# Performance work log

Hardware: AMD Instinct MI355X
Metric: run time of the kernel (lower is better)

The kernel has to match this reference:

```python
import jax, jax.numpy as jnp
from jax import lax
import numpy as np


D_MODEL = 1024
BATCH = 8
SEQ = 8192
DEPTH = 1
DEC_BATCH = 8
DEC_SEQ = 2048

GRID_W = 64
PLE_DIM = 256
POOL_WIDTH = 1024
POOL_GROUPS = 4
POOL_GROUP_WIDTH = POOL_WIDTH // POOL_GROUPS
POOL_WINDOWS = (2, 4, 8, 16)
N_Q_HEADS = 16
N_KV_HEADS = 4
HEADS_PER_KV = N_Q_HEADS // N_KV_HEADS
HEAD_DIM = 64
Q_WIDTH = N_Q_HEADS * HEAD_DIM
KV_WIDTH = N_KV_HEADS * HEAD_DIM
ROPE_AXIS_DIM = HEAD_DIM // 2
ROPE_BASE = 10000.0
Q_BLOCK = 128
EPS = 1e-6
IN_SPLITS = (POOL_WIDTH, POOL_WIDTH, Q_WIDTH, KV_WIDTH, KV_WIDTH, Q_WIDTH, D_MODEL, D_MODEL)
IN_WIDTH = sum(IN_SPLITS)
SPLIT_POINTS = tuple(int(v) for v in np.cumsum(IN_SPLITS)[:-1])


def rms_norm(x, g):
    xf = x.astype(jnp.float32)
    y = xf * lax.rsqrt(jnp.mean(xf * xf, axis=-1, keepdims=True) + EPS)
    return (y * g.astype(jnp.float32)).astype(x.dtype)


def rope_1d(x, pos):
    dim = x.shape[-1]
    freqs = ROPE_BASE ** (-jnp.arange(0, dim, 2, dtype=jnp.float32) / dim)
    ang = pos[:, None] * freqs[None, :]
    cos = jnp.cos(ang)[None, :, None, :]
    sin = jnp.sin(ang)[None, :, None, :]
    xf = x.astype(jnp.float32)
    x1, x2 = xf[..., : dim // 2], xf[..., dim // 2:]
    out = jnp.concatenate([x1 * cos - x2 * sin, x2 * cos + x1 * sin], axis=-1)
    return out.astype(x.dtype)


def axial_rope(x, pos_row, pos_col):
    return jnp.concatenate([rope_1d(x[..., :ROPE_AXIS_DIM], pos_row),
                            rope_1d(x[..., ROPE_AXIS_DIM:], pos_col)], axis=-1)


def pool_mixer(u, pool_w, pool_scale):
    B, T, _ = u.shape
    uf = u.astype(jnp.float32)
    c = jnp.concatenate([jnp.zeros((B, 1, POOL_WIDTH), jnp.float32), jnp.cumsum(uf, axis=1)], axis=1)
    t = jnp.arange(T)
    groups = []
    for gi, w in enumerate(POOL_WINDOWS):
        sl = slice(gi * POOL_GROUP_WIDTH, (gi + 1) * POOL_GROUP_WIDTH)
        lo = jnp.clip(t - w // 2, 0, T)
        hi = jnp.clip(t + w - w // 2, 0, T)
        cnt = (hi - lo).astype(jnp.float32)
        cg = c[:, :, sl]
        mean = (cg[:, hi] - cg[:, lo]) / cnt[None, :, None]
        groups.append(mean - uf[..., sl])
    pooled = jnp.stack(groups, axis=2).astype(u.dtype)
    mixed = jnp.einsum('btgc,gcd->btgd', pooled, pool_w).reshape(B, T, POOL_WIDTH)
    return mixed * pool_scale


def block_attention(q, k, v):
    B, T, _, _ = q.shape
    n_blk = T // Q_BLOCK
    scale = HEAD_DIM ** -0.5
    qb = q.reshape(B, n_blk, Q_BLOCK, N_KV_HEADS, HEADS_PER_KV, HEAD_DIM)
    qb = jnp.moveaxis(qb, 1, 0)

    def one_block(qi):
        s = jnp.einsum('bqkgd,bskd->bkgqs', qi, k, preferred_element_type=jnp.float32) * scale
        p = jax.nn.softmax(s, axis=-1)
        return jnp.einsum('bkgqs,bskd->bqkgd', p.astype(v.dtype), v)

    o = lax.map(one_block, qb)
    return jnp.moveaxis(o, 0, 1).reshape(B, T, Q_WIDTH)


def encoder_layer(x, p_i, norm_pre, w_in, pool_w, pool_scale, w_branch_a, q_norm, k_norm,
                  w_branch_b, w_out, norm_post, ple_norm, w_ple_gate, w_ple_in):
    B, T, _ = x.shape
    rows = T // GRID_W
    pos_row = jnp.repeat(jnp.arange(rows, dtype=jnp.float32), GRID_W)
    pos_col = jnp.tile(jnp.arange(GRID_W, dtype=jnp.float32), rows)

    h = rms_norm(x, norm_pre)
    u = h @ w_in
    ua, za, q, k, v, zb, ma, mb = jnp.split(u, SPLIT_POINTS, axis=-1)

    a = pool_mixer(ua, pool_w, pool_scale) * jax.nn.silu(za)
    a = a @ w_branch_a

    q = rms_norm(q.reshape(B, T, N_Q_HEADS, HEAD_DIM), q_norm)
    k = rms_norm(k.reshape(B, T, N_KV_HEADS, HEAD_DIM), k_norm)
    v = v.reshape(B, T, N_KV_HEADS, HEAD_DIM)
    q = axial_rope(q, pos_row, pos_col)
    k = axial_rope(k, pos_row, pos_col)
    b = block_attention(q, k, v) * jax.nn.silu(zb)
    b = b @ w_branch_b

    merged = jax.nn.sigmoid(ma) * a + jax.nn.sigmoid(mb) * b
    x = x + rms_norm(merged @ w_out, norm_post)

    gate = jax.nn.sigmoid(rms_norm(x, ple_norm) @ w_ple_gate)
    return x + gate * (p_i @ w_ple_in)


def trunk(x, p, norm_pre, w_in, pool_w, pool_scale, w_branch_a, q_norm, k_norm,
          w_branch_b, w_out, norm_post, ple_norm, w_ple_gate, w_ple_in):
    for i in range(DEPTH):
        x = encoder_layer(x, p[i], norm_pre[i], w_in[i], pool_w[i], pool_scale[i], w_branch_a[i],
                          q_norm[i], k_norm[i], w_branch_b[i], w_out[i], norm_post[i],
                          ple_norm[i], w_ple_gate[i], w_ple_in[i])
    return x


def setup_inputs(seed: int = 0) -> dict:
    key = jax.random.key(seed)
    ks = jax.random.split(key, 20)
    f32 = jnp.float32

    def nrm(k, shape, scale=1.0):
        return jax.random.normal(k, shape, f32) * scale

    return {
        'x_prompt': nrm(ks[0], (BATCH, SEQ, D_MODEL)),
        'x_sample': nrm(ks[1], (DEC_BATCH, DEC_SEQ, D_MODEL)),
        'p_prompt': nrm(ks[2], (DEPTH, BATCH, SEQ, PLE_DIM)),
        'p_sample': nrm(ks[3], (DEPTH, DEC_BATCH, DEC_SEQ, PLE_DIM)),
        'norm_pre': 1.0 + nrm(ks[4], (DEPTH, D_MODEL), 0.05),
        'w_in': nrm(ks[5], (DEPTH, D_MODEL, IN_WIDTH), D_MODEL ** -0.5),
        'pool_w': nrm(ks[6], (DEPTH, POOL_GROUPS, POOL_GROUP_WIDTH, POOL_GROUP_WIDTH), POOL_GROUP_WIDTH ** -0.5),
        'pool_scale': 1.0 + nrm(ks[7], (DEPTH, POOL_WIDTH), 0.05),
        'w_branch_a': nrm(ks[8], (DEPTH, POOL_WIDTH, D_MODEL), POOL_WIDTH ** -0.5),
        'q_norm': 1.0 + nrm(ks[9], (DEPTH, HEAD_DIM), 0.05),
        'k_norm': 1.0 + nrm(ks[10], (DEPTH, HEAD_DIM), 0.05),
        'w_branch_b': nrm(ks[11], (DEPTH, Q_WIDTH, D_MODEL), Q_WIDTH ** -0.5),
        'w_out': nrm(ks[12], (DEPTH, D_MODEL, D_MODEL), D_MODEL ** -0.5),
        'norm_post': 1.0 + nrm(ks[13], (DEPTH, D_MODEL), 0.05),
        'ple_norm': 1.0 + nrm(ks[14], (DEPTH, D_MODEL), 0.05),
        'w_ple_gate': nrm(ks[15], (DEPTH, D_MODEL, D_MODEL), D_MODEL ** -0.5),
        'w_ple_in': nrm(ks[16], (DEPTH, PLE_DIM, D_MODEL), PLE_DIM ** -0.5),
    }


def reference(x_prompt, x_sample, p_prompt, p_sample, norm_pre, w_in, pool_w, pool_scale, w_branch_a,
              q_norm, k_norm, w_branch_b, w_out, norm_post, ple_norm, w_ple_gate, w_ple_in):
    y_prompt = trunk(x_prompt, p_prompt, norm_pre, w_in, pool_w, pool_scale, w_branch_a, q_norm, k_norm,
                     w_branch_b, w_out, norm_post, ple_norm, w_ple_gate, w_ple_in)
    y_sample = trunk(x_sample, p_sample, norm_pre, w_in, pool_w, pool_scale, w_branch_a, q_norm, k_norm,
                     w_branch_b, w_out, norm_post, ple_norm, w_ple_gate, w_ple_in)
    return (y_prompt, y_sample)
```

## Files before the change

### kernel.hip

```cpp
#include <hip/hip_runtime.h>
#include <hip/hip_cooperative_groups.h>
#include <hip/hip_bf16.h>
#include <cstdio>
#include <cstdint>
#include <cmath>
namespace cg = cooperative_groups;

namespace pg8 {
#define PG8_LAS __attribute__((address_space(3)))
typedef unsigned short bf16_t;
typedef short bf16x8 __attribute__((ext_vector_type(8)));
typedef float f32x4 __attribute__((ext_vector_type(4)));
typedef unsigned u32x4 __attribute__((ext_vector_type(4)));
constexpr int BM = 256, BK = 64, HALF = 128, HTB = HALF * BK * 2  , STAGE_BYTES = 8 * HTB, NXCD = 8, WGM = 8;

__host__ __device__ __forceinline__ int lds_byte(int r, int c) { const int st = (r >> 4) * 2 + (c >> 5), rr = r & 15, cc = c & 31, ob = rr * 64 + cc * 2; return st * 1024 + (ob ^ (((ob >> 9) & 1) << 5)); }
__host__ __device__ __forceinline__ void stage_rc(int b, int& R, int& C) { const int st = b / 1024, sb = b % 1024, swz = sb ^ (((sb >> 9) & 1) << 5); R = (st >> 1) * 16 + swz / 64; C = (st & 1) * 32 + (swz % 64) / 2; }
__host__ __device__ __forceinline__ int perm32(int rho) { const int n = rho >> 4, i = rho & 15; return 8 * (i >> 2) + 4 * n + (i & 3); }

struct Unit { int pm, pn; };
struct Gemm { const bf16_t* A; const bf16_t* A2; const bf16_t* Bt; int lda, ldb, K, K1; size_t a_pn_off; };

struct StaticOrder {
    int nM, nN, nwg, G, c;
// ... 17 lines not shown
__device__ __forceinline__ void unpack8(const u32x4& w, f32x4& v0, f32x4& v1) { v0 = (f32x4){bf_lo(w.x), bf_hi(w.x), bf_lo(w.y), bf_hi(w.y)}; v1 = (f32x4){bf_lo(w.z), bf_hi(w.z), bf_lo(w.w), bf_hi(w.w)}; }

struct EpiIn {
    static constexpr bool PERM = true, AFTER_DRAIN = false, MID = false;
    bf16_t *ua, *sza, *q, *k, *v, *szb, *ma, *mb;
    __device__ __forceinline__ void operator()(const f32x4 (&acc)[2][2][4][2], const Unit& u, int wr, int wc, int fr, int fq) const {
        const int pn = u.pn; bf16_t* base; int ldc = 1024, ct; bool act = false;
        if (pn < 4) { base = ua; ct = pn; }
        else if (pn < 8) { base = sza; ct = pn - 4; act = true; }
        else if (pn < 12) { base = q; ct = pn - 8; }
        else if (pn == 12) { base = k; ct = 0; ldc = 256; }
        else if (pn == 13) { base = v; ct = 0; ldc = 256; }
        else if (pn < 18) { base = szb; ct = pn - 14; act = true; }
        else if (pn < 22) { base = ma; ct = pn - 18; }
        else { base = mb; ct = pn - 22; }
        const int row0 = u.pm * BM + wr * 64 + fr, col0 = ct * BM + wc * 32 + 8 * fq;
#pragma unroll
        for (int ai = 0; ai < 2; ++ai)
#pragma unroll
            for (int m = 0; m < 4; ++m) { bf16_t* rowp = base + (size_t)(row0 + ai * HALF + m * 16) * ldc + col0;
#pragma unroll
                for (int bj = 0; bj < 2; ++bj) { f32x4 v0 = acc[ai][bj][m][0], v1 = acc[ai][bj][m][1];
                    if (act) {
#pragma unroll
                        for (int e = 0; e < 4; ++e) { v0[e] = fsilu(v0[e]); v1[e] = fsilu(v1[e]); } }
                    *(u32x4*)(rowp + bj * HALF) = pack8(v0, v1); } }
    }
};
struct EpiPlain {
    static constexpr bool PERM = true, AFTER_DRAIN = false, MID = false;
    bf16_t* O; int ldc;
    __device__ __forceinline__ void operator()(const f32x4 (&acc)[2][2][4][2], const Unit& u, int wr, int wc, int fr, int fq) const {
        const int row0 = u.pm * BM + wr * 64 + fr, col0 = u.pn * BM + wc * 32 + 8 * fq;
#pragma unroll
        for (int ai = 0; ai < 2; ++ai)
#pragma unroll
            for (int m = 0; m < 4; ++m) { bf16_t* rowp = O + (size_t)(row0 + ai * HALF + m * 16) * ldc + col0;
#pragma unroll
                for (int bj = 0; bj < 2; ++bj) *(u32x4*)(rowp + bj * HALF) = pack8(acc[ai][bj][m][0], acc[ai][bj][m][1]); }
    }
};
struct EpiPool {
    static constexpr bool PERM = true, AFTER_DRAIN = false, MID = false;
    bf16_t* O; const bf16_t* sza; const float* pscale;
    __device__ __forceinline__ void operator()(const f32x4 (&acc)[2][2][4][2], const Unit& u, int wr, int wc, int fr, int fq) const {
        const int row0 = u.pm * BM + wr * 64 + fr, col0 = u.pn * BM + wc * 32 + 8 * fq;
        f32x4 ps[2][2];
#pragma unroll
        for (int bj = 0; bj < 2; ++bj)
#pragma unroll
            for (int n = 0; n < 2; ++n) ps[bj][n] = *(const f32x4*)(pscale + col0 + bj * HALF + 4 * n);
#pragma unroll
        for (int ai = 0; ai < 2; ++ai)
#pragma unroll
            for (int m = 0; m < 4; ++m) { const size_t off = (size_t)(row0 + ai * HALF + m * 16) * 1024 + col0;
#pragma unroll
                for (int bj = 0; bj < 2; ++bj) { const u32x4 gw = *(const u32x4*)(sza + off + bj * HALF); f32x4 g0, g1; unpack8(gw, g0, g1);
                    const f32x4 v0 = acc[ai][bj][m][0] * ps[bj][0] * g0, v1 = acc[ai][bj][m][1] * ps[bj][1] * g1;
                    *(u32x4*)(O + off + bj * HALF) = pack8(v0, v1); } }
    }
};
struct EpiMerge {
    static constexpr bool PERM = true, AFTER_DRAIN = false, MID = true;
    bf16_t* O; const bf16_t* ma; const bf16_t* mb;
    __device__ __forceinline__ void mid(f32x4 (&acc)[2][2][4][2], const Unit& u, int wr, int wc, int fr, int fq) const {
        int row0 = u.pm * BM + wr * 64 + fr, col0 = u.pn * BM + wc * 32 + 8 * fq;
        asm volatile("" : "+v"(row0), "+v"(col0));
#pragma unroll
        for (int ai = 0; ai < 2; ++ai)
#pragma unroll
            for (int m = 0; m < 4; ++m) { const size_t off = (size_t)(row0 + ai * HALF + m * 16) * 1024 + col0;
#pragma unroll
                for (int bj = 0; bj < 2; ++bj) { const u32x4 aw = *(const u32x4*)(ma + off + bj * HALF), bw = *(const u32x4*)(mb + off + bj * HALF);
                    f32x4 a0, a1, b0, b1; unpack8(aw, a0, a1); unpack8(bw, b0, b1);
#pragma unroll
                    for (int e = 0; e < 4; ++e) {
                        const float ea0 = __builtin_amdgcn_exp2f(-1.4426950408889634f * a0[e]), ea1 = __builtin_amdgcn_exp2f(-1.4426950408889634f * a1[e]);
                        const float eb0 = __builtin_amdgcn_exp2f(-1.4426950408889634f * fmaxf(b0[e], -60.f)), eb1 = __builtin_amdgcn_exp2f(-1.4426950408889634f * fmaxf(b1[e], -60.f));
                        acc[ai][bj][m][0][e] *= (1.0f + eb0) * __builtin_amdgcn_rcpf(1.0f + ea0);
                        acc[ai][bj][m][1][e] *= (1.0f + eb1) * __builtin_amdgcn_rcpf(1.0f + ea1); } }
                asm volatile("" : "+v"(acc[ai][0][m][0]), "+v"(acc[ai][0][m][1]), "+v"(acc[ai][1][m][0]), "+v"(acc[ai][1][m][1]) :: "memory"); }
    }
    __device__ __forceinline__ void operator()(const f32x4 (&acc)[2][2][4][2], const Unit& u, int wr, int wc, int fr, int fq) const {
        const int row0 = u.pm * BM + wr * 64 + fr, col0 = u.pn * BM + wc * 32 + 8 * fq;
#pragma unroll
        for (int ai = 0; ai < 2; ++ai)
#pragma unroll
            for (int m = 0; m < 4; ++m) { const size_t off = (size_t)(row0 + ai * HALF + m * 16) * 1024 + col0;
#pragma unroll
                for (int bj = 0; bj < 2; ++bj) { const u32x4 bw = *(const u32x4*)(mb + off + bj * HALF); f32x4 b0, b1; unpack8(bw, b0, b1); f32x4 v0 = acc[ai][bj][m][0], v1 = acc[ai][bj][m][1];
#pragma unroll
                    for (int e = 0; e < 4; ++e) { v0[e] *= fsigmoid(fmaxf(b0[e], -60.f)); v1[e] *= fsigmoid(fmaxf(b1[e], -60.f)); }
                    *(u32x4*)(O + off + bj * HALF) = pack8(v0, v1); } }
    }
};
struct EpiFinal {
    static constexpr bool PERM = true, AFTER_DRAIN = false, MID = false;
    float* out; const bf16_t* pe;
    __device__ __forceinline__ void operator()(const f32x4 (&acc)[2][2][4][2], const Unit& u, int wr, int wc, int fr, int fq) const {
        const int row0 = u.pm * BM + wr * 64 + fr, col0 = u.pn * BM + wc * 32 + 8 * fq;
#pragma unroll
        for (int ai = 0; ai < 2; ++ai)
#pragma unroll
            for (int m = 0; m < 4; ++m) { const size_t off = (size_t)(row0 + ai * HALF + m * 16) * 1024 + col0;
#pragma unroll
                for (int bj = 0; bj < 2; ++bj) { const u32x4 pw = *(const u32x4*)(pe + off + bj * HALF); f32x4 p0, p1; unpack8(pw, p0, p1);
                    float* op = out + off + bj * HALF; const f32x4 x0 = *(const f32x4*)op, x1 = *(const f32x4*)(op + 4);
                    f32x4 g0 = acc[ai][bj][m][0], g1 = acc[ai][bj][m][1];
#pragma unroll
                    for (int e = 0; e < 4; ++e) { g0[e] = x0[e] + fsigmoid(g0[e]) * p0[e]; g1[e] = x1[e] + fsigmoid(g1[e]) * p1[e]; }
                    *(f32x4*)op = g0; *(f32x4*)(op + 4) = g1; } }
    }
};

template <class Epi, class Sched, bool ALIGN_EPI = false, bool SP2 = false>
__device__ __forceinline__ void gemm_phase(PG8_LAS unsigned char* lds, const Gemm g, const Sched& S, const Epi& E) {
    const int tid = threadIdx.x, wid = __builtin_amdgcn_readfirstlane(tid >> 6), lane = tid & 63, wr = wid >> 2, wc = wid & 3, fr = lane & 15, fq = lane >> 4;
    const int nt = g.K / BK, nth = g.K1 / BK;
    unsigned voffA[2], voffB[2];
#pragma unroll
    for (int i = 0; i < 2; ++i) { int R, C; stage_rc(tid * 16 + i * 8192, R, C); const int Rb = Epi::PERM ? ((R & ~31) + perm32(R & 31)) : R;
        voffA[i] = (unsigned)(R * g.lda + C) * 2u; voffB[i] = (unsigned)(Rb * g.ldb + C) * 2u; }
    const size_t kstep = (size_t)(BK * 2);
    const size_t hstepA = (size_t)HALF * g.lda * 2, hstepB = (size_t)HALF * g.ldb * 2;
    const size_t tstepA = 2 * hstepA, tstepB = 2 * hstepB;
    const unsigned ldsw = (unsigned)wid * 1024u;
    const int aoff = lds_byte(wr * 64 + fr, fq * 8), boff = lds_byte(wc * 32 + fr, fq * 8);
#define PG8_SA(b, h) (((b) * 2 + (h)) * HTB)
#define PG8_SB(b, h) ((4 + (b) * 2 + (h)) * HTB)
// ... 170 lines not shown
    asm volatile("s_waitcnt lgkmcnt(0)":::"memory");SBAR();
    #define PK(k) (bf16x8){lo[k][0],lo[k][1],lo[k][2],lo[k][3],hi[k][0],hi[k][1],hi[k][2],hi[k][3]}
    o[d0]=__builtin_amdgcn_mfma_f32_32x32x16_bf16(pa0,PK(0),o[d0],0,0,0);
    o[d0]=__builtin_amdgcn_mfma_f32_32x32x16_bf16(pa1,PK(1),o[d0],0,0,0);
    o[d0]=__builtin_amdgcn_mfma_f32_32x32x16_bf16(pa2,PK(2),o[d0],0,0,0);
    o[d0]=__builtin_amdgcn_mfma_f32_32x32x16_bf16(pa3,PK(3),o[d0],0,0,0);
    #undef PK
  }
}
#define ATTN_STORE16(p,v) (*(u32x4*)(p)=(v))
__device__ __forceinline__ float abf_lo(unsigned w){return __uint_as_float(w<<16);}
__device__ __forceinline__ float abf_hi(unsigned w){return __uint_as_float(w&0xffff0000u);}
__device__ __forceinline__ u32x4 mulgate(const u32x4&v,const u32x4&g){u32x4 r;
  r.x=cvtpk_s(abf_lo(v.x)*abf_lo(g.x),abf_hi(v.x)*abf_hi(g.x)); r.y=cvtpk_s(abf_lo(v.y)*abf_lo(g.y),abf_hi(v.y)*abf_hi(g.y));
  r.z=cvtpk_s(abf_lo(v.z)*abf_lo(g.z),abf_hi(v.z)*abf_hi(g.z)); r.w=cvtpk_s(abf_lo(v.w)*abf_lo(g.w),abf_hi(v.w)*abf_hi(g.w)); return r;}
template<int THRL> __device__ __forceinline__ void attn_unit(long qrow0,long kvrow0,int NT,int h,const bf16*Q,const bf16*__restrict__ K,const bf16*__restrict__ V,bf16*O,const bf16*__restrict__ Gt,char*shm){
  const int tid=threadIdx.x,lane=tid&63,r32=lane&31,hi=lane>>5; const int wid=__builtin_amdgcn_readfirstlane(tid>>6);
  const bf16*Qw=Q+(qrow0+wid*QBLK)*QP+h*D;
  const bf16*Kh=K+kvrow0*KP+(h>>2)*D,*Vh=V+kvrow0*KP+(h>>2)*D;
  const unsigned lds0=(unsigned)(uintptr_t)shm;
  float*wsf=(float*)(shm+LDS_WS)+wid*64;
  const bf16*ksrc=Kh+(long)lane*KP+wid*8;
  const bf16*vsrc=Vh+(long)(16*(wid&3)+(lane>>2))*KP+(wid>>2)*32+(lane&3)*8;
  const unsigned kdst=lds0+LDS_K+wid*1024, vdst=lds0+LDS_V+wid*1024;
  #define DMA_K(t,slot) glds16(ksrc+(long)(t)*KVBLK*KP,(unsigned)__builtin_amdgcn_readfirstlane(kdst+(slot)))
  #define DMA_V(t,slot) glds16(vsrc+(long)(t)*KVBLK*KP,(unsigned)__builtin_amdgcn_readfirstlane(vdst+(slot)))
  const int vb0=(int)(lds0+LDS_V)+((lane>>4)&1)*32+(lane&3)*8+(4*hi+((lane&15)>>2))*64;
  const char*Kbase=shm+LDS_K; bf16x8 kf[8];
  const lds_cptr shm3=(lds_cptr)shm; const lds_cptr kp0=shm3+LDS_K+hi*1024+r32*16; const lds_cptr vp0=shm3+LDS_V+((lane>>4)&1)*32+(lane&3)*8+(4*hi+((lane&15)>>2))*64;
  DMA_K(0,0);DMA_V(0,0);DMA_K(1,SLOTB);
  bf16x8 qr[4];
  #pragma unroll
  for(int d0=0;d0<4;++d0)qr[d0]=*reinterpret_cast<const bf16x8*>(&Qw[(long)r32*QP+d0*16+hi*8]);
  float mhat=0.f,l_reg=0.f;f32x16 o[2];o[0]=f32x16{};o[1]=f32x16{};f32x16 negm=f32x16{};asm volatile("":"+v"(negm));
  #define CMASK(P0,P1,t) do{}while(0)
  bool resc=false;
  #define START(P0,P1) do{ const float rm=rowmax(P0,P1); resc=false; \
    { const float dl=rm; mhat=fadd_s(mhat,dl); \
      _Pragma("unroll") for(int r=0;r<16;++r){P0[r]=fsub_s(P0[r],dl);P1[r]=fsub_s(P1[r],dl);} \
      _Pragma("unroll") for(int r=0;r<16;++r)negm[r]=-mhat; asm volatile("":"+v"(negm)); } \
    _Pragma("unroll") for(int r=0;r<16;++r)P0[r]=__builtin_amdgcn_exp2f(P0[r]); }while(0)
  #define RESC() do{ if(resc){ asm volatile("s_waitcnt lgkmcnt(0)":::"memory"); \
      _Pragma("unroll") for(int d_=0;d_<2;++d_) _Pragma("unroll") for(int r=0;r<16;++r)o[d_][r]*=wsf[crow(r,hi)]; } }while(0)
  f32x16 pA0,pA1,pB0,pB1;
  int sl_prev=0,sl_cur=0,sl_next=SLOTB;
  #define ROT() do{sl_prev=sl_cur;sl_cur=sl_next;sl_next=(sl_next==(NSLOT-1)*SLOTB)?0:sl_next+SLOTB;}while(0)
  DMA_K(2,2*SLOTB);
  WAIT_BAR(3);
// ... 107 lines not shown

constexpr int NWAVES = 8;
constexpr int D = 1024, TP = 8192, TS = 2048, NB = 8;
constexpr int MP = NB * TP, MS = NB * TS, M = MP + MS;
constexpr int INW = 6656, PLE = 256;
constexpr float EPS = 1e-6f;
#ifndef MK_N_LAUNCHES
#define MK_N_LAUNCHES 1
#endif
constexpr int N_LAUNCHES = MK_N_LAUNCHES;
constexpr int N_PHASES = 8;

constexpr size_t MiB = 1u << 20;
constexpr size_t WS_CTL = 0, CTL_ZERO_BYTES = 64 * 1024;
constexpr size_t WS_WIN = 2 * MiB;
constexpr size_t WS_WPOOL = 15 * MiB;
constexpr size_t WS_WAB = 16 * MiB;
constexpr size_t WS_WO = 20 * MiB;
constexpr size_t WS_WG = 22 * MiB;
constexpr size_t WS_WPLE = 24 * MiB;
constexpr size_t WS_PBF = 26 * MiB;
constexpr size_t WS_RA = 80 * MiB;
constexpr size_t WS_RB = 240 * MiB;
constexpr size_t WS_RC = 400 * MiB;
constexpr size_t WS_RD = 560 * MiB;
constexpr size_t WS_RE = 720 * MiB;
constexpr size_t WS_RK = 880 * MiB;
constexpr size_t WS_RV = 920 * MiB;
constexpr size_t WS_END = 960 * MiB;

constexpr int RING_BYTES = 131072;
constexpr int LDS_BYTES = 147456;
constexpr int MISC_OFF = RING_BYTES;

#define GAS __attribute__((address_space(1)))
#define LAS __attribute__((address_space(3)))
typedef unsigned short bf16;
typedef unsigned v4u __attribute__((ext_vector_type(4)));
typedef unsigned v2u __attribute__((ext_vector_type(2)));
typedef float f32x4 __attribute__((ext_vector_type(4)));
#define LDS_WAIT() asm volatile("s_waitcnt lgkmcnt(0)" ::: "memory")
#define VM_WAIT() asm volatile("s_waitcnt vmcnt(0)" ::: "memory")
__device__ __forceinline__ unsigned pk2(float lo, float hi) { return pg8::cvt_pk_bf16(lo, hi); }
__device__ __forceinline__ float blo(unsigned w) { return __uint_as_float(w << 16); }
__device__ __forceinline__ float bhi(unsigned w) { return __uint_as_float(w & 0xffff0000u); }

#define XB_TMO      128
#define XB_XCNT(j)  (256  + 64 * (j))
// ... 81 lines not shown
    const int c = lane & 7;
#pragma unroll
    for (int j = 0; j < 4; ++j) { const int n = (lane >> 3) + 8 * j; const LAS float* s = scr + (8 * c) * 33 + n;
        v4u o; o.x = pk2(s[0 * 33], s[1 * 33]); o.y = pk2(s[2 * 33], s[3 * 33]); o.z = pk2(s[4 * 33], s[5 * 33]); o.w = pk2(s[6 * 33], s[7 * 33]);
        *(GAS v4u*)(WT + (size_t)(row_off + n0 + n) * ldt + koff + k0 + 8 * c) = o; }
    LDS_WAIT(); asm volatile("" ::: "memory");
}
__device__ __forceinline__ const float* xrow_ptr(const Args& a, int m) { return m < MP ? a.x_p + (size_t)m * D : a.x_s + (size_t)(m - MP) * D; }

__device__ __forceinline__ void phase0(const Args& a, LAS unsigned char* lds, int vcu, int G) {
    int tid = threadIdx.x; asm volatile("" : "+v"(tid));
    const int lane = tid & 63, wave = __builtin_amdgcn_readfirstlane(tid >> 6);
    LAS float* scr = (LAS float*)(lds + wave * 16384);
    const int gw = vcu * NWAVES + wave, NGW = G * NWAVES;
    unsigned char* ws = a.ws;
    constexpr int I_IN = (D / 64) * (INW / 32), I_POOL = (256 / 64) * (256 / 32), I_SQ = (D / 64) * (D / 32), I_PLE = (PLE / 64) * (D / 32);
    constexpr int NITEMS = I_IN + 4 * I_POOL + 4 * I_SQ + I_PLE;
    for (int it = gw; it < NITEMS; it += NGW) {
        int r = it;
        if (r < I_IN) { p0_transpose_item(a.w_in, D, INW, (bf16*)(ws + WS_WIN), 0, D, 0, scr, r, lane); continue; } r -= I_IN;
        if (r < 4 * I_POOL) { const int g = r / I_POOL; p0_transpose_item(a.pool_w + (size_t)g * 65536, 256, 256, (bf16*)(ws + WS_WPOOL), g * 256, 256, 0, scr, r % I_POOL, lane); continue; } r -= 4 * I_POOL;
        if (r < I_SQ) { p0_transpose_item(a.w_a, D, D, (bf16*)(ws + WS_WAB), 0, 2048, 0, scr, r, lane); continue; } r -= I_SQ;
        if (r < I_SQ) { p0_transpose_item(a.w_b, D, D, (bf16*)(ws + WS_WAB), 0, 2048, 1024, scr, r, lane); continue; } r -= I_SQ;
        if (r < I_SQ) { p0_transpose_item(a.w_out, D, D, (bf16*)(ws + WS_WO), 0, D, 0, scr, r, lane); continue; } r -= I_SQ;
        if (r < I_SQ) { p0_transpose_item(a.w_gate, D, D, (bf16*)(ws + WS_WG), 0, D, 0, scr, r, lane); continue; } r -= I_SQ;
        p0_transpose_item(a.w_ple, PLE, D, (bf16*)(ws + WS_WPLE), 0, PLE, 0, scr, r, lane);
    }
    f32x4 gpre[4];
#pragma unroll
    for (int j = 0; j < 4; ++j) gpre[j] = ((const GAS f32x4*)a.norm_pre)[lane + 64 * j];
    bf16* H = (bf16*)(ws + WS_RA); bf16* PB = (bf16*)(ws + WS_PBF);
    for (int m = gw; m < M; m += NGW) {
        const GAS f32x4* xr = (const GAS f32x4*)xrow_ptr(a, m) + lane;
        f32x4 v[4]; float s = 0.f;
#pragma unroll
        for (int j = 0; j < 4; ++j) { v[j] = xr[64 * j]; s += (v[j].x * v[j].x + v[j].y * v[j].y) + (v[j].z * v[j].z + v[j].w * v[j].w); }
// ... 28 lines not shown
        const float pr = __shfl_xor(av[i], 1);
        const float freq = __builtin_amdgcn_exp2f(-(float)i * 0.83048202372184058696f);
        float rev = pos * freq * 0.15915494309189533577f; rev = __builtin_amdgcn_fractf(rev);
        const float sn = __builtin_amdgcn_sinf(rev), cs = __builtin_amdgcn_cosf(rev);
        o[i] = (av[i] * cs + sgn * pr * sn) * scale;
    }
    v4u r0, r1;
    r0.x = pk2(o[0], o[1]); r0.y = pk2(o[2], o[3]); r0.z = pk2(o[4], o[5]); r0.w = pk2(o[6], o[7]);
    r1.x = pk2(o[8], o[9]); r1.y = pk2(o[10], o[11]); r1.z = pk2(o[12], o[13]); r1.w = pk2(o[14], o[15]);
    ((GAS v4u*)ptr)[0] = r0; ((GAS v4u*)ptr)[1] = r1;
}
__device__ __forceinline__ int tok_of_row(int m) { return m < MP ? (m & (TP - 1)) : (m & (TS - 1)); }
__device__ __forceinline__ void phase2(const Args& a, int vcu, int G) {
    int tid = threadIdx.x; asm volatile("" : "+v"(tid));
    const int lane = tid & 63, wave = __builtin_amdgcn_readfirstlane(tid >> 6);
    unsigned char* ws = a.ws;
    bf16* Q = (bf16*)(ws + WS_RD); bf16* K = (bf16*)(ws + WS_RK);
    const int gw = vcu * NWAVES + wave, NGW = G * NWAVES;
    constexpr float C2 = 0.125f * 1.4426950408889634f;
    for (int m = gw; m < M; m += NGW) normrope16(Q + (size_t)m * D + lane * 16, tok_of_row(m), lane & 3, a.q_norm, C2);
    for (int m4 = gw; m4 < M / 4; m4 += NGW) { const int m = m4 * 4 + (lane >> 4); normrope16(K + (size_t)m * 256 + (lane & 15) * 16, tok_of_row(m), lane & 3, a.k_norm, 1.0f); }
    const bf16* UA = (const bf16*)(ws + WS_RB); bf16* PO = (bf16*)(ws + WS_RA);
    const int cc = tid & 31, rsub = tid >> 5;
    for (int it = vcu; it < (M / 64) * 4; it += G) {
        const int g = it & 3, rb = it >> 2, half = 1 << g;
#pragma unroll 1
        for (int rr = 0; rr < 4; ++rr) {
            const int m = rb * 64 + rr * 16 + rsub;
            const int T = m < MP ? TP : TS, s0 = m < MP ? (m & ~(TP - 1)) : (m & ~(TS - 1)), t = m - s0;
            const int lo = max(t - half, 0), hi = min(t + half, T);
            float acc[8];
#pragma unroll
            for (int e = 0; e < 8; ++e) acc[e] = 0.f;
            const bf16* colp = UA + (size_t)s0 * D + g * 256 + cc * 8;
#pragma unroll 1
            for (int s = lo; s < hi; ++s) { const v4u w = *(const GAS v4u*)(colp + (size_t)s * D);
                acc[0] += blo(w.x); acc[1] += bhi(w.x); acc[2] += blo(w.y); acc[3] += bhi(w.y); acc[4] += blo(w.z); acc[5] += bhi(w.z); acc[6] += blo(w.w); acc[7] += bhi(w.w); }
            const v4u own = *(const GAS v4u*)(colp + (size_t)t * D);
            const float inv = 1.0f / (float)(hi - lo);
            v4u o; o.x = pk2(acc[0] * inv - blo(own.x), acc[1] * inv - bhi(own.x)); o.y = pk2(acc[2] * inv - blo(own.y), acc[3] * inv - bhi(own.y));
            o.z = pk2(acc[4] * inv - blo(own.z), acc[5] * inv - bhi(own.z)); o.w = pk2(acc[6] * inv - blo(own.w), acc[7] * inv - bhi(own.w));
            *(GAS v4u*)(PO + (size_t)m * D + g * 256 + cc * 8) = o;
        }
    }
}

__device__ __forceinline__ void phase6(const Args& a, int vcu, int G) {
    int tid = threadIdx.x; asm volatile("" : "+v"(tid));
    const int lane = tid & 63, wave = __builtin_amdgcn_readfirstlane(tid >> 6);
    unsigned char* ws = a.ws;
    const bf16* Y = (const bf16*)(ws + WS_RA); bf16* H2 = (bf16*)(ws + WS_RB);
    const int gw = vcu * NWAVES + wave, NGW = G * NWAVES;
    f32x4 gpost[4], gple[4];
#pragma unroll
    for (int j = 0; j < 4; ++j) { gpost[j] = ((const GAS f32x4*)a.norm_post)[lane + 64 * j]; gple[j] = ((const GAS f32x4*)a.ple_norm)[lane + 64 * j]; }
    for (int m = gw; m < M; m += NGW) {
        const GAS f32x4* xr = (const GAS f32x4*)xrow_ptr(a, m) + lane;
        const GAS v2u* yr = (const GAS v2u*)(Y + (size_t)m * D) + lane;
// ... 58 lines not shown
    if (IN(0)) { for (int rep = 0; rep < REPS(0); ++rep) phase0(args, lds, vcu, G); }
    SEAM(0);
    if (IN(1)) for (int rep = 0; rep < REPS(1); ++rep) {
        pg8::Gemm g{RA, RA, (const bf16*)(ws + WS_WIN), D, D, D, D, 0};
        pg8::StaticOrder S; S.init(M, INW, G, bx);
        pg8::EpiIn E{RB, RC, RD, RK, RV, RE, MA, MB};
        pg8::gemm_phase<pg8::EpiIn, pg8::StaticOrder, true, true>(lds, g, S, E);
    }
    SEAM(1);
    if (IN(2)) { phase2(args, vcu, G); }
    SEAM(2);
    if (IN(3)) {
        long qrow0, kvrow0; int NT, h;
        for (int rep = 0; rep < REPS(3); ++rep)
        for (int i = 0; attn_next(i, vcu, G, qrow0, kvrow0, NT, h); ++i)
            attn_body::attn_unit<8>(qrow0, kvrow0, NT, h, (const attn_body::bf16*)RD, (const attn_body::bf16*)RK, (const attn_body::bf16*)RV, (attn_body::bf16*)((REPS(3) == 2 && rep == 0) ? RB : RD), (const attn_body::bf16*)RE, (char*)lds_raw);
        pg8::Gemm g{RA, RA, (const bf16*)(ws + WS_WPOOL), D, 256, 256, 256, 512};
        pg8::StaticOrder S; S.init(M, D, G, bx);
        pg8::EpiPool E{RB, RC, args.pool_scale};
        pg8::gemm_phase<pg8::EpiPool, pg8::StaticOrder, true, true>(lds, g, S, E);
    }
    SEAM(3);
    if (IN(4)) for (int rep = 0; rep < REPS(4); ++rep) {
        pg8::Gemm g{RB, RD, (const bf16*)(ws + WS_WAB), D, 2048, 2048, 1024, 0};
        pg8::StaticOrder S; S.init(M, D, G, bx);
        pg8::EpiMerge E{RC, MA, MB};
        pg8::gemm_phase<pg8::EpiMerge, pg8::StaticOrder, true, true>(lds, g, S, E);
    }
    SEAM(4);
    if (IN(5)) for (int rep = 0; rep < REPS(5); ++rep) {
        { pg8::Gemm g{RC, RC, (const bf16*)(ws + WS_WO), D, D, D, D, 0};
          pg8::StaticOrder S; S.init(M, D, G, bx);
          pg8::EpiPlain E{RA, D};
          pg8::gemm_phase<pg8::EpiPlain, pg8::StaticOrder, true, true>(lds, g, S, E); }
        { pg8::Gemm g{(const bf16*)(ws + WS_PBF), (const bf16*)(ws + WS_PBF), (const bf16*)(ws + WS_WPLE), PLE, PLE, PLE, PLE, 0};
          pg8::StaticOrder S; S.init(M, D, G, bx);
          pg8::EpiPlain E{RD, D};
          pg8::gemm_phase<pg8::EpiPlain, pg8::StaticOrder, true, true>(lds, g, S, E); }
    }
    SEAM(5);
    if (IN(6)) { for (int rep = 0; rep < REPS(6); ++rep) phase6(args, vcu, G); }
    SEAM(6);
    if (IN(7)) {
        pg8::Gemm g{RB, RB, (const bf16*)(ws + WS_WG), D, D, D, D, 0};
        pg8::StaticOrder S; S.init(M, D, G, bx);
        pg8::EpiFinal E{args.out, RD};
        pg8::gemm_phase<pg8::EpiFinal, pg8::StaticOrder, true, true>(lds, g, S, E);
    }
#undef IN
#undef SEAM
}

extern "C" void kernel_launch(void* const* d_in, const int* in_sizes, int n_in, void* d_out, int out_size, void* d_ws, size_t ws_size, hipStream_t stream) {
// ... 33 lines not shown
```

Baseline: 5.632 ms.

## Fold pool projection into input weights and fuse q norm-rope into attention

Precomputes W_in·pool_w in phase 0, so the input GEMM emits projected pool features directly and the separate pool GEMM goes away. Pooling now runs as a windowed sum in a tail pass after attention, with pool_scale and the gate fused in. Q RMS-norm and axial RoPE move into the attention unit's Q load, leaving phase 2 to handle only K. Also adds a DupOrder scheduler for repeated GEMMs and pins address registers with asm barriers. The gain is fewer full-size passes over activations, at the cost of extra per-call weight precompute and recomputing the Q norm on each load.

```diff
diff --git a/kernel.hip b/kernel.hip
--- a/kernel.hip
+++ b/kernel.hip
@@ -55,7 +55,7 @@
         else if (pn < 18) { base = szb; ct = pn - 14; act = true; }
         else if (pn < 22) { base = ma; ct = pn - 18; }
         else { base = mb; ct = pn - 22; }
-        const int row0 = u.pm * BM + wr * 64 + fr, col0 = ct * BM + wc * 32 + 8 * fq;
+        int row0 = u.pm * BM + wr * 64 + fr, col0 = ct * BM + wc * 32 + 8 * fq; asm volatile("" : "+v"(row0), "+v"(col0));
 #pragma unroll
         for (int ai = 0; ai < 2; ++ai)
 #pragma unroll
@@ -72,33 +72,13 @@
     static constexpr bool PERM = true, AFTER_DRAIN = false, MID = false;
     bf16_t* O; int ldc;
     __device__ __forceinline__ void operator()(const f32x4 (&acc)[2][2][4][2], const Unit& u, int wr, int wc, int fr, int fq) const {
-        const int row0 = u.pm * BM + wr * 64 + fr, col0 = u.pn * BM + wc * 32 + 8 * fq;
+        int row0 = u.pm * BM + wr * 64 + fr, col0 = u.pn * BM + wc * 32 + 8 * fq; asm volatile("" : "+v"(row0), "+v"(col0));
 #pragma unroll
         for (int ai = 0; ai < 2; ++ai)
 #pragma unroll
             for (int m = 0; m < 4; ++m) { bf16_t* rowp = O + (size_t)(row0 + ai * HALF + m * 16) * ldc + col0;
 #pragma unroll
                 for (int bj = 0; bj < 2; ++bj) *(u32x4*)(rowp + bj * HALF) = pack8(acc[ai][bj][m][0], acc[ai][bj][m][1]); }
-    }
-};
-struct EpiPool {
-    static constexpr bool PERM = true, AFTER_DRAIN = false, MID = false;
-    bf16_t* O; const bf16_t* sza; const float* pscale;
-    __device__ __forceinline__ void operator()(const f32x4 (&acc)[2][2][4][2], const Unit& u, int wr, int wc, int fr, int fq) const {
-        const int row0 = u.pm * BM + wr * 64 + fr, col0 = u.pn * BM + wc * 32 + 8 * fq;
-        f32x4 ps[2][2];
-#pragma unroll
-        for (int bj = 0; bj < 2; ++bj)
-#pragma unroll
-            for (int n = 0; n < 2; ++n) ps[bj][n] = *(const f32x4*)(pscale + col0 + bj * HALF + 4 * n);
-#pragma unroll
-        for (int ai = 0; ai < 2; ++ai)
-#pragma unroll
-            for (int m = 0; m < 4; ++m) { const size_t off = (size_t)(row0 + ai * HALF + m * 16) * 1024 + col0;
-#pragma unroll
-                for (int bj = 0; bj < 2; ++bj) { const u32x4 gw = *(const u32x4*)(sza + off + bj * HALF); f32x4 g0, g1; unpack8(gw, g0, g1);
-                    const f32x4 v0 = acc[ai][bj][m][0] * ps[bj][0] * g0, v1 = acc[ai][bj][m][1] * ps[bj][1] * g1;
-                    *(u32x4*)(O + off + bj * HALF) = pack8(v0, v1); } }
     }
 };
 struct EpiMerge {
@@ -123,7 +103,7 @@
                 asm volatile("" : "+v"(acc[ai][0][m][0]), "+v"(acc[ai][0][m][1]), "+v"(acc[ai][1][m][0]), "+v"(acc[ai][1][m][1]) :: "memory"); }
     }
     __device__ __forceinline__ void operator()(const f32x4 (&acc)[2][2][4][2], const Unit& u, int wr, int wc, int fr, int fq) const {
-        const int row0 = u.pm * BM + wr * 64 + fr, col0 = u.pn * BM + wc * 32 + 8 * fq;
+        int row0 = u.pm * BM + wr * 64 + fr, col0 = u.pn * BM + wc * 32 + 8 * fq; asm volatile("" : "+v"(row0), "+v"(col0));
 #pragma unroll
         for (int ai = 0; ai < 2; ++ai)
 #pragma unroll
@@ -139,7 +119,7 @@
     static constexpr bool PERM = true, AFTER_DRAIN = false, MID = false;
     float* out; const bf16_t* pe;
     __device__ __forceinline__ void operator()(const f32x4 (&acc)[2][2][4][2], const Unit& u, int wr, int wc, int fr, int fq) const {
-        const int row0 = u.pm * BM + wr * 64 + fr, col0 = u.pn * BM + wc * 32 + 8 * fq;
+        int row0 = u.pm * BM + wr * 64 + fr, col0 = u.pn * BM + wc * 32 + 8 * fq; asm volatile("" : "+v"(row0), "+v"(col0));
 #pragma unroll
         for (int ai = 0; ai < 2; ++ai)
 #pragma unroll
@@ -154,6 +134,13 @@
     }
 };
 
+struct DupOrder {
+    StaticOrder S; int dup;
+    __device__ void init(int M_, int N_, int G_, int c_, int dup_) { S.init(M_, N_, G_, c_); dup = dup_; }
+    __device__ bool next(int i, Unit& u) const { if (dup > 1) { const int rounds = S.nwg / S.G; if (i >= dup * rounds) return false; i %= rounds; } return S.next(i, u); }
+    __device__ __forceinline__ void a_ready(const Unit&) const {}
+    __device__ __forceinline__ void done(const Unit&) const {}
+};
 template <class Epi, class Sched, bool ALIGN_EPI = false, bool SP2 = false>
 __device__ __forceinline__ void gemm_phase(PG8_LAS unsigned char* lds, const Gemm g, const Sched& S, const Epi& E) {
     const int tid = threadIdx.x, wid = __builtin_amdgcn_readfirstlane(tid >> 6), lane = tid & 63, wr = wid >> 2, wc = wid & 3, fr = lane & 15, fq = lane >> 4;
@@ -354,7 +341,31 @@
 __device__ __forceinline__ u32x4 mulgate(const u32x4&v,const u32x4&g){u32x4 r;
   r.x=cvtpk_s(abf_lo(v.x)*abf_lo(g.x),abf_hi(v.x)*abf_hi(g.x)); r.y=cvtpk_s(abf_lo(v.y)*abf_lo(g.y),abf_hi(v.y)*abf_hi(g.y));
   r.z=cvtpk_s(abf_lo(v.z)*abf_lo(g.z),abf_hi(v.z)*abf_hi(g.z)); r.w=cvtpk_s(abf_lo(v.w)*abf_lo(g.w),abf_hi(v.w)*abf_hi(g.w)); return r;}
-template<int THRL> __device__ __forceinline__ void attn_unit(long qrow0,long kvrow0,int NT,int h,const bf16*Q,const bf16*__restrict__ K,const bf16*__restrict__ V,bf16*O,const bf16*__restrict__ Gt,char*shm){
+__device__ __forceinline__ void qnormrope(bf16x8*qr,const float*__restrict__ qn,int t,int hi){
+  typedef float f4_t __attribute__((ext_vector_type(4)));
+  float y[4][8]; float ss=0.f;
+  #pragma unroll
+  for(int d0=0;d0<4;++d0){ const u32x4 w=__builtin_bit_cast(u32x4,qr[d0]);
+    #pragma unroll
+    for(int i=0;i<4;++i){ y[d0][2*i]=__uint_as_float(w[i]<<16); y[d0][2*i+1]=__uint_as_float(w[i]&0xffff0000u); ss+=y[d0][2*i]*y[d0][2*i]+y[d0][2*i+1]*y[d0][2*i+1]; } }
+  ss+=__shfl_xor(ss,32);
+  const float rstd=1.0f/sqrtf(ss*(1.0f/64.0f)+1e-6f);
+  #pragma unroll
+  for(int d0=0;d0<4;++d0){ const f4_t g0=*(const f4_t*)(qn+16*d0+8*hi), g1=*(const f4_t*)(qn+16*d0+8*hi+4);
+    #pragma unroll
+    for(int i=0;i<4;++i){ y[d0][i]*=rstd*g0[i]; y[d0][4+i]*=rstd*g1[i]; } }
+  const float prow=(float)(t>>6), pcol=(float)(t&63);
+  #pragma unroll
+  for(int j=0;j<8;++j){
+    const float freq=__builtin_amdgcn_exp2f(-(float)(8*hi+j)*0.83048202372184058696f)*0.15915494309189533577f;
+    const float rr=__builtin_amdgcn_fractf(prow*freq), rc=__builtin_amdgcn_fractf(pcol*freq);
+    const float sr=__builtin_amdgcn_sinf(rr), cr=__builtin_amdgcn_cosf(rr), sc=__builtin_amdgcn_sinf(rc), cc=__builtin_amdgcn_cosf(rc);
+    const float a0=y[0][j], b0=y[1][j], a1=y[2][j], b1=y[3][j];
+    y[0][j]=(a0*cr-b0*sr)*C2; y[1][j]=(b0*cr+a0*sr)*C2; y[2][j]=(a1*cc-b1*sc)*C2; y[3][j]=(b1*cc+a1*sc)*C2; }
+  #pragma unroll
+  for(int d0=0;d0<4;++d0){ u32x4 w; w.x=cvtpk_s(y[d0][0],y[d0][1]); w.y=cvtpk_s(y[d0][2],y[d0][3]); w.z=cvtpk_s(y[d0][4],y[d0][5]); w.w=cvtpk_s(y[d0][6],y[d0][7]); qr[d0]=__builtin_bit_cast(bf16x8,w); }
+}
+template<int THRL> __device__ __forceinline__ void attn_unit(long qrow0,long kvrow0,int NT,int h,const bf16*Q,const bf16*__restrict__ K,const bf16*__restrict__ V,bf16*O,const bf16*__restrict__ Gt,const float*__restrict__ qn,char*shm){
   const int tid=threadIdx.x,lane=tid&63,r32=lane&31,hi=lane>>5; const int wid=__builtin_amdgcn_readfirstlane(tid>>6);
   const bf16*Qw=Q+(qrow0+wid*QBLK)*QP+h*D;
   const bf16*Kh=K+kvrow0*KP+(h>>2)*D,*Vh=V+kvrow0*KP+(h>>2)*D;
@@ -372,6 +383,7 @@
   bf16x8 qr[4];
   #pragma unroll
   for(int d0=0;d0<4;++d0)qr[d0]=*reinterpret_cast<const bf16x8*>(&Qw[(long)r32*QP+d0*16+hi*8]);
+  qnormrope(qr,qn,(int)(qrow0-kvrow0)+wid*QBLK+r32,hi);
   float mhat=0.f,l_reg=0.f;f32x16 o[2];o[0]=f32x16{};o[1]=f32x16{};f32x16 negm=f32x16{};asm volatile("":"+v"(negm));
   #define CMASK(P0,P1,t) do{}while(0)
   bool resc=false;
@@ -509,7 +521,6 @@
 constexpr size_t MiB = 1u << 20;
 constexpr size_t WS_CTL = 0, CTL_ZERO_BYTES = 64 * 1024;
 constexpr size_t WS_WIN = 2 * MiB;
-constexpr size_t WS_WPOOL = 15 * MiB;
 constexpr size_t WS_WAB = 16 * MiB;
 constexpr size_t WS_WO = 20 * MiB;
 constexpr size_t WS_WG = 22 * MiB;
@@ -526,7 +537,7 @@
 
 constexpr int RING_BYTES = 131072;
 constexpr int LDS_BYTES = 147456;
-constexpr int MISC_OFF = RING_BYTES;
+constexpr int MISC_OFF = LDS_BYTES - 256;
 
 #define GAS __attribute__((address_space(1)))
 #define LAS __attribute__((address_space(3)))
@@ -638,12 +649,35 @@
     LAS float* scr = (LAS float*)(lds + wave * 16384);
     const int gw = vcu * NWAVES + wave, NGW = G * NWAVES;
     unsigned char* ws = a.ws;
-    constexpr int I_IN = (D / 64) * (INW / 32), I_POOL = (256 / 64) * (256 / 32), I_SQ = (D / 64) * (D / 32), I_PLE = (PLE / 64) * (D / 32);
-    constexpr int NITEMS = I_IN + 4 * I_POOL + 4 * I_SQ + I_PLE;
+    {
+        LAS float* At = (LAS float*)lds; LAS float* Bt = (LAS float*)(lds + 64 * 257 * 4 + 64);
+        bf16* WT = (bf16*)(ws + WS_WIN);
+        for (int tile = vcu; tile < 256; tile += G) {
+            const int kb = tile >> 4, g = (tile >> 2) & 3, db = tile & 3, k0 = 64 * kb, d0 = 64 * db;
+#pragma unroll
+            for (int i = 0; i < 8; ++i) { const int row = (tid >> 6) + 8 * i, c4 = tid & 63;
+                const f32x4 v = *(const GAS f32x4*)(a.w_in + (size_t)(k0 + row) * INW + g * 256 + 4 * c4);
+                LAS float* d = At + row * 257 + 4 * c4; d[0] = v.x; d[1] = v.y; d[2] = v.z; d[3] = v.w; }
+#pragma unroll
+            for (int i = 0; i < 8; ++i) { const int c = (tid >> 4) + 32 * i, c4 = tid & 15;
+                *(LAS f32x4*)(Bt + c * 64 + 4 * c4) = *(const GAS f32x4*)(a.pool_w + (size_t)g * 65536 + (size_t)c * 256 + d0 + 4 * c4); }
+            __syncthreads();
+            float acc[8];
+#pragma unroll
+            for (int j = 0; j < 8; ++j) acc[j] = 0.f;
+#pragma unroll 4
+            for (int c = 0; c < 256; ++c) { const float av = At[lane * 257 + c]; const f32x4 b0 = *(const LAS f32x4*)(Bt + c * 64 + wave * 8), b1 = *(const LAS f32x4*)(Bt + c * 64 + wave * 8 + 4);
+                acc[0] += av * b0.x; acc[1] += av * b0.y; acc[2] += av * b0.z; acc[3] += av * b0.w; acc[4] += av * b1.x; acc[5] += av * b1.y; acc[6] += av * b1.z; acc[7] += av * b1.w; }
+#pragma unroll
+            for (int j = 0; j < 8; ++j) WT[(size_t)(g * 256 + d0 + wave * 8 + j) * D + k0 + lane] = (bf16)(pk2(acc[j], 0.f) & 0xffffu);
+            __syncthreads();
+        }
+    }
+    constexpr int I_IN = (D / 64) * ((INW - 1024) / 32), I_SQ = (D / 64) * (D / 32), I_PLE = (PLE / 64) * (D / 32);
+    constexpr int NITEMS = I_IN + 4 * I_SQ + I_PLE;
     for (int it = gw; it < NITEMS; it += NGW) {
         int r = it;
-        if (r < I_IN) { p0_transpose_item(a.w_in, D, INW, (bf16*)(ws + WS_WIN), 0, D, 0, scr, r, lane); continue; } r -= I_IN;
-        if (r < 4 * I_POOL) { const int g = r / I_POOL; p0_transpose_item(a.pool_w + (size_t)g * 65536, 256, 256, (bf16*)(ws + WS_WPOOL), g * 256, 256, 0, scr, r % I_POOL, lane); continue; } r -= 4 * I_POOL;
+        if (r < I_IN) { const int kb = r / 176, nb = 32 + r % 176; p0_transpose_item(a.w_in, D, INW, (bf16*)(ws + WS_WIN), 0, D, 0, scr, kb * (INW / 32) + nb, lane); continue; } r -= I_IN;
         if (r < I_SQ) { p0_transpose_item(a.w_a, D, D, (bf16*)(ws + WS_WAB), 0, 2048, 0, scr, r, lane); continue; } r -= I_SQ;
         if (r < I_SQ) { p0_transpose_item(a.w_b, D, D, (bf16*)(ws + WS_WAB), 0, 2048, 1024, scr, r, lane); continue; } r -= I_SQ;
         if (r < I_SQ) { p0_transpose_item(a.w_out, D, D, (bf16*)(ws + WS_WO), 0, D, 0, scr, r, lane); continue; } r -= I_SQ;
@@ -702,34 +736,49 @@
 __device__ __forceinline__ void phase2(const Args& a, int vcu, int G) {
     int tid = threadIdx.x; asm volatile("" : "+v"(tid));
     const int lane = tid & 63, wave = __builtin_amdgcn_readfirstlane(tid >> 6);
+    bf16* K = (bf16*)(a.ws + WS_RK);
+    const int gw = vcu * NWAVES + wave, NGW = G * NWAVES;
+    for (int m4 = gw; m4 < M / 4; m4 += NGW) { const int m = m4 * 4 + (lane >> 4); normrope16(K + (size_t)m * 256 + (lane & 15) * 16, tok_of_row(m), lane & 3, a.k_norm, 1.0f); }
+}
+template <int W> __device__ __forceinline__ void pool_item(const bf16* Z, const bf16* SZA, bf16* AO, const float* pscale, int g, int rb, int cc, int rsub) {
+    const f32x4 ps0 = *(const GAS f32x4*)(pscale + g * 256 + cc * 8), ps1 = *(const GAS f32x4*)(pscale + g * 256 + cc * 8 + 4);
+    constexpr int half = W / 2;
+#pragma unroll 1
+    for (int rr = 0; rr < 4; ++rr) {
+        const int m = rb * 64 + rr * 16 + rsub;
+        const int T = m < MP ? TP : TS, s0 = m < MP ? (m & ~(TP - 1)) : (m & ~(TS - 1)), t = m - s0;
+        const bf16* colp = Z + (size_t)s0 * D + g * 256 + cc * 8;
+        v4u wv[W];
+#pragma unroll
+        for (int i = 0; i < W; ++i) { const int sidx = t - half + i; const int sc = min(max(sidx, 0), T - 1); wv[i] = *(const GAS v4u*)(colp + (size_t)sc * D); }
+        const v4u gz = *(const GAS v4u*)(SZA + (size_t)m * D + g * 256 + cc * 8);
+        float acc[8];
+#pragma unroll
+        for (int e = 0; e < 8; ++e) acc[e] = 0.f;
+#pragma unroll
+        for (int i = 0; i < W; ++i) { const int sidx = t - half + i; const float wgt = (sidx >= 0 && sidx < T) ? 1.f : 0.f; const v4u w = wv[i];
+            acc[0] += wgt * blo(w.x); acc[1] += wgt * bhi(w.x); acc[2] += wgt * blo(w.y); acc[3] += wgt * bhi(w.y); acc[4] += wgt * blo(w.z); acc[5] += wgt * bhi(w.z); acc[6] += wgt * blo(w.w); acc[7] += wgt * bhi(w.w); }
+        const v4u own = wv[half];
+        const int lo = max(t - half, 0), hi = min(t + half, T);
+        const float inv = 1.0f / (float)(hi - lo);
+        v4u o; o.x = pk2((acc[0] * inv - blo(own.x)) * ps0.x * blo(gz.x), (acc[1] * inv - bhi(own.x)) * ps0.y * bhi(gz.x));
+        o.y = pk2((acc[2] * inv - blo(own.y)) * ps0.z * blo(gz.y), (acc[3] * inv - bhi(own.y)) * ps0.w * bhi(gz.y));
+        o.z = pk2((acc[4] * inv - blo(own.z)) * ps1.x * blo(gz.z), (acc[5] * inv - bhi(own.z)) * ps1.y * bhi(gz.z));
+        o.w = pk2((acc[6] * inv - blo(own.w)) * ps1.z * blo(gz.w), (acc[7] * inv - bhi(own.w)) * ps1.w * bhi(gz.w));
+        *(GAS v4u*)(AO + (size_t)m * D + g * 256 + cc * 8) = o;
+    }
+}
+__device__ __forceinline__ void pool_tail(const Args& a, int vcu, int G) {
+    int tid = threadIdx.x; asm volatile("" : "+v"(tid));
     unsigned char* ws = a.ws;
-    bf16* Q = (bf16*)(ws + WS_RD); bf16* K = (bf16*)(ws + WS_RK);
-    const int gw = vcu * NWAVES + wave, NGW = G * NWAVES;
-    constexpr float C2 = 0.125f * 1.4426950408889634f;
-    for (int m = gw; m < M; m += NGW) normrope16(Q + (size_t)m * D + lane * 16, tok_of_row(m), lane & 3, a.q_norm, C2);
-    for (int m4 = gw; m4 < M / 4; m4 += NGW) { const int m = m4 * 4 + (lane >> 4); normrope16(K + (size_t)m * 256 + (lane & 15) * 16, tok_of_row(m), lane & 3, a.k_norm, 1.0f); }
-    const bf16* UA = (const bf16*)(ws + WS_RB); bf16* PO = (bf16*)(ws + WS_RA);
+    const bf16* Z = (const bf16*)(ws + WS_RB); const bf16* SZA = (const bf16*)(ws + WS_RC); bf16* AO = (bf16*)(ws + WS_RA);
     const int cc = tid & 31, rsub = tid >> 5;
     for (int it = vcu; it < (M / 64) * 4; it += G) {
-        const int g = it & 3, rb = it >> 2, half = 1 << g;
-#pragma unroll 1
-        for (int rr = 0; rr < 4; ++rr) {
-            const int m = rb * 64 + rr * 16 + rsub;
-            const int T = m < MP ? TP : TS, s0 = m < MP ? (m & ~(TP - 1)) : (m & ~(TS - 1)), t = m - s0;
-            const int lo = max(t - half, 0), hi = min(t + half, T);
-            float acc[8];
-#pragma unroll
-            for (int e = 0; e < 8; ++e) acc[e] = 0.f;
-            const bf16* colp = UA + (size_t)s0 * D + g * 256 + cc * 8;
-#pragma unroll 1
-            for (int s = lo; s < hi; ++s) { const v4u w = *(const GAS v4u*)(colp + (size_t)s * D);
-                acc[0] += blo(w.x); acc[1] += bhi(w.x); acc[2] += blo(w.y); acc[3] += bhi(w.y); acc[4] += blo(w.z); acc[5] += bhi(w.z); acc[6] += blo(w.w); acc[7] += bhi(w.w); }
-            const v4u own = *(const GAS v4u*)(colp + (size_t)t * D);
-            const float inv = 1.0f / (float)(hi - lo);
-            v4u o; o.x = pk2(acc[0] * inv - blo(own.x), acc[1] * inv - bhi(own.x)); o.y = pk2(acc[2] * inv - blo(own.y), acc[3] * inv - bhi(own.y));
-            o.z = pk2(acc[4] * inv - blo(own.z), acc[5] * inv - bhi(own.z)); o.w = pk2(acc[6] * inv - blo(own.w), acc[7] * inv - bhi(own.w));
-            *(GAS v4u*)(PO + (size_t)m * D + g * 256 + cc * 8) = o;
-        }
+        const int g = it & 3, rb = it >> 2;
+        if (g == 0) pool_item<2>(Z, SZA, AO, a.pool_scale, g, rb, cc, rsub);
+        else if (g == 1) pool_item<4>(Z, SZA, AO, a.pool_scale, g, rb, cc, rsub);
+        else if (g == 2) pool_item<8>(Z, SZA, AO, a.pool_scale, g, rb, cc, rsub);
+        else pool_item<16>(Z, SZA, AO, a.pool_scale, g, rb, cc, rsub);
     }
 }
 
@@ -818,29 +867,26 @@
         long qrow0, kvrow0; int NT, h;
         for (int rep = 0; rep < REPS(3); ++rep)
         for (int i = 0; attn_next(i, vcu, G, qrow0, kvrow0, NT, h); ++i)
-            attn_body::attn_unit<8>(qrow0, kvrow0, NT, h, (const attn_body::bf16*)RD, (const attn_body::bf16*)RK, (const attn_body::bf16*)RV, (attn_body::bf16*)((REPS(3) == 2 && rep == 0) ? RB : RD), (const attn_body::bf16*)RE, (char*)lds_raw);
-        pg8::Gemm g{RA, RA, (const bf16*)(ws + WS_WPOOL), D, 256, 256, 256, 512};
-        pg8::StaticOrder S; S.init(M, D, G, bx);
-        pg8::EpiPool E{RB, RC, args.pool_scale};
-        pg8::gemm_phase<pg8::EpiPool, pg8::StaticOrder, true, true>(lds, g, S, E);
+            attn_body::attn_unit<8>(qrow0, kvrow0, NT, h, (const attn_body::bf16*)RD, (const attn_body::bf16*)RK, (const attn_body::bf16*)RV, (attn_body::bf16*)((REPS(3) == 2 && rep == 0) ? RB : RD), (const attn_body::bf16*)RE, args.q_norm, (char*)lds_raw);
+        for (int rep = 0; rep < REPS(8); ++rep) pool_tail(args, vcu, G);
     }
     SEAM(3);
-    if (IN(4)) for (int rep = 0; rep < REPS(4); ++rep) {
-        pg8::Gemm g{RB, RD, (const bf16*)(ws + WS_WAB), D, 2048, 2048, 1024, 0};
-        pg8::StaticOrder S; S.init(M, D, G, bx);
+    if (IN(4)) {
+        pg8::Gemm g{RA, RD, (const bf16*)(ws + WS_WAB), D, 2048, 2048, 1024, 0};
+        pg8::DupOrder S; S.init(M, D, G, bx, REPS(4));
         pg8::EpiMerge E{RC, MA, MB};
-        pg8::gemm_phase<pg8::EpiMerge, pg8::StaticOrder, true, true>(lds, g, S, E);
+        pg8::gemm_phase<pg8::EpiMerge, pg8::DupOrder, true, true>(lds, g, S, E);
     }
     SEAM(4);
-    if (IN(5)) for (int rep = 0; rep < REPS(5); ++rep) {
+    if (IN(5)) {
         { pg8::Gemm g{RC, RC, (const bf16*)(ws + WS_WO), D, D, D, D, 0};
-          pg8::StaticOrder S; S.init(M, D, G, bx);
+          pg8::DupOrder S; S.init(M, D, G, bx, REPS(5));
           pg8::EpiPlain E{RA, D};
-          pg8::gemm_phase<pg8::EpiPlain, pg8::StaticOrder, true, true>(lds, g, S, E); }
+          pg8::gemm_phase<pg8::EpiPlain, pg8::DupOrder, true, true>(lds, g, S, E); }
         { pg8::Gemm g{(const bf16*)(ws + WS_PBF), (const bf16*)(ws + WS_PBF), (const bf16*)(ws + WS_WPLE), PLE, PLE, PLE, PLE, 0};
-          pg8::StaticOrder S; S.init(M, D, G, bx);
+          pg8::DupOrder S; S.init(M, D, G, bx, REPS(9));
           pg8::EpiPlain E{RD, D};
-          pg8::gemm_phase<pg8::EpiPlain, pg8::StaticOrder, true, true>(lds, g, S, E); }
+          pg8::gemm_phase<pg8::EpiPlain, pg8::DupOrder, true, true>(lds, g, S, E); }
     }
     SEAM(5);
     if (IN(6)) { for (int rep = 0; rep < REPS(6); ++rep) phase6(args, vcu, G); }
```

After: 5.304 ms. 1.06x faster.
